# Kernel tuning notes

Measured on AMD Instinct MI355X. Metric: run time of the kernel, lower is better.

## Reference

```python
"""One-layer hybrid decoder trunk: parallel sliding-window GQA (with sinks) and HGRN2 branches, merged by per-channel sigmoid gates.

Inputs:
  x          (BATCH, SEQ, D_MODEL) float32 residual stream
  positions  (BATCH, SEQ) int32 token positions (rotary)
  per-layer parameters stacked on a leading DEPTH axis, plus a trunk-level
  HGRN2 lower-bound table (DEPTH + 1, HGRN_FORGET_WIDTH) and a final norm gain.
Output:
  (BATCH, SEQ, D_MODEL) final-RMSNorm'd residual stream.
"""
import jax, jax.numpy as jnp
from jax import lax
import numpy as np

D_MODEL = 2048
BATCH = 2
SEQ = 16384
DEPTH = 1

ATTN_HEADS = 16
ATTN_KV_HEADS = 4
ATTN_HEAD_DIM = 64
ATTN_GROUP = ATTN_HEADS // ATTN_KV_HEADS
ATTN_WIDTH = ATTN_HEADS * ATTN_HEAD_DIM
KV_WIDTH = ATTN_KV_HEADS * ATTN_HEAD_DIM
WINDOW = 128
ATTN_BLOCK = 128
ROPE_THETA = 10000.0

HGRN_WIDTH = D_MODEL // 2
HGRN_EXPAND = 128
HGRN_HEADS = HGRN_WIDTH // HGRN_EXPAND
HGRN_KEY_DIM = HGRN_EXPAND
HGRN_VALUE_DIM = HGRN_WIDTH // HGRN_HEADS
HGRN_FORGET_WIDTH = HGRN_HEADS * HGRN_KEY_DIM
HGRN_CHUNK = 64

NORM_EPS = 1e-6

IN_SPLITS = (
    ATTN_WIDTH,
    KV_WIDTH,
    KV_WIDTH,
    ATTN_WIDTH,
    HGRN_FORGET_WIDTH,
    HGRN_FORGET_WIDTH,
    HGRN_WIDTH,
    HGRN_WIDTH,
    D_MODEL,
    D_MODEL,
)
IN_WIDTH = int(sum(IN_SPLITS))
SPLIT_POINTS = tuple(int(s) for s in np.cumsum(IN_SPLITS)[:-1])


def rms_norm(x, gain):
    xf = x.astype(jnp.float32)
    y = xf * lax.rsqrt(jnp.mean(xf * xf, axis=-1, keepdims=True) + NORM_EPS)
    return (y * gain.astype(jnp.float32)).astype(x.dtype)


def rotary(x, positions):
    half = x.shape[-1] // 2
    inv_freq = ROPE_THETA ** (-jnp.arange(half, dtype=jnp.float32) / half)
    ang = positions.astype(jnp.float32)[..., None] * inv_freq
    cos = jnp.cos(ang)[:, :, None, :]
    sin = jnp.sin(ang)[:, :, None, :]
    xf = x.astype(jnp.float32)
    x1, x2 = xf[..., :half], xf[..., half:]
    return jnp.concatenate([x1 * cos - x2 * sin, x2 * cos + x1 * sin], axis=-1).astype(x.dtype)


def sliding_window_attention(q, k, v, sinks):
    B, T = q.shape[0], q.shape[1]
    nb = T // ATTN_BLOCK
    qb = q.reshape(B, nb, ATTN_BLOCK, ATTN_KV_HEADS, ATTN_GROUP, ATTN_HEAD_DIM)

    def with_prev(a):
        ab = a.reshape(B, nb, ATTN_BLOCK, ATTN_KV_HEADS, ATTN_HEAD_DIM)
        prev = jnp.pad(ab[:, :-1], ((0, 0), (1, 0), (0, 0), (0, 0), (0, 0)))
        return jnp.concatenate([prev, ab], axis=2)

    kb, vb = with_prev(k), with_prev(v)
    scores = jnp.einsum('bnqhgd,bnkhd->bnhgqk', qb, kb).astype(jnp.float32) * (ATTN_HEAD_DIM ** -0.5)
    q_pos = jnp.arange(ATTN_BLOCK)[:, None] + ATTN_BLOCK
    k_pos = jnp.arange(2 * ATTN_BLOCK)[None, :]
    rel = q_pos - k_pos
    band = (rel >= 0) & (rel < WINDOW)
    has_prev = (jnp.arange(nb) > 0)[:, None, None] | (k_pos >= ATTN_BLOCK)[None]
    mask = band[None] & has_prev
    scores = jnp.where(mask[None, :, None, None], scores, -jnp.inf)
    sink = jnp.broadcast_to(
        sinks.astype(jnp.float32).reshape(1, 1, ATTN_KV_HEADS, ATTN_GROUP, 1, 1),
        scores.shape[:-1] + (1,))
    probs = jax.nn.softmax(jnp.concatenate([scores, sink], axis=-1), axis=-1)[..., :-1]
    out = jnp.einsum('bnhgqk,bnkhd->bnqhgd', probs.astype(v.dtype), vb)
    return out.reshape(B, T, ATTN_WIDTH)


def hgrn2_chunked(q, k, v, log_f):
    B, T, H, dk = q.shape
    dv = v.shape[-1]
    nc = T // HGRN_CHUNK

    def to_chunks(a):
        return a.reshape(B, nc, HGRN_CHUNK, H, a.shape[-1]).transpose(1, 0, 2, 3, 4)

    qc, kc, vc = to_chunks(q), to_chunks(k), to_chunks(v)
    bc = jnp.cumsum(to_chunks(log_f), axis=2)
    causal = jnp.tril(jnp.ones((HGRN_CHUNK, HGRN_CHUNK), dtype=bool))[None, :, :, None, None]

    def step(S, inp):
        qt, kt, vt, bt = inp
        diff = bt[:, :, None] - bt[:, None, :]
        decay = jnp.exp(jnp.where(causal, diff, -jnp.inf))
        scores = jnp.einsum('bthd,bshd,btshd->bhts', qt, kt, decay)
        o_intra = jnp.einsum('bhts,bshv->bthv', scores, vt)
        o_inter = jnp.einsum('bthd,bhdv->bthv', qt * jnp.exp(bt), S)
        b_last = bt[:, -1]
        k_dec = kt * jnp.exp(b_last[:, None] - bt)
        S_new = jnp.exp(b_last)[..., None] * S + jnp.einsum('bshd,bshv->bhdv', k_dec, vt)
        return S_new, o_intra + o_inter

    S0 = jnp.zeros((B, H, dk, dv), dtype=jnp.float32)
    _, o = lax.scan(step, S0, (qc, kc, vc, bc))
    return o.transpose(1, 0, 2, 3, 4).reshape(B, T, H, dv)


def setup_inputs(seed: int = 0) -> dict:
    key = jax.random.key(seed)
    ks = jax.random.split(key, 11)
    f32 = jnp.float32
    x = jax.random.normal(ks[0], (BATCH, SEQ, D_MODEL), f32)
    positions = jnp.broadcast_to(jnp.arange(SEQ, dtype=jnp.int32), (BATCH, SEQ))
    norm_gain = 1.0 + 0.02 * jax.random.normal(ks[1], (DEPTH, D_MODEL), f32)
    w_in = jax.random.normal(ks[2], (DEPTH, D_MODEL, IN_WIDTH), f32) * D_MODEL ** -0.5
    attn_sinks = 0.5 * jax.random.normal(ks[3], (DEPTH, ATTN_HEADS), f32)
    hgrn_lower_bounds = 0.1 * jax.random.normal(ks[4], (DEPTH + 1, HGRN_FORGET_WIDTH), f32)
    hgrn_norm_gain = 1.0 + 0.02 * jax.random.normal(ks[5], (DEPTH, HGRN_HEADS, HGRN_VALUE_DIM), f32)
    w_attn_out = jax.random.normal(ks[6], (DEPTH, ATTN_WIDTH, D_MODEL), f32) * ATTN_WIDTH ** -0.5
    w_hgrn_out = jax.random.normal(ks[7], (DEPTH, HGRN_WIDTH, D_MODEL), f32) * HGRN_WIDTH ** -0.5
    w_o = jax.random.normal(ks[8], (DEPTH, D_MODEL, D_MODEL), f32) * D_MODEL ** -0.5
    final_norm_gain = 1.0 + 0.02 * jax.random.normal(ks[9], (D_MODEL,), f32)
    return {"x": x, "positions": positions, "norm_gain": norm_gain, "w_in": w_in,
            "attn_sinks": attn_sinks, "hgrn_lower_bounds": hgrn_lower_bounds,
            "hgrn_norm_gain": hgrn_norm_gain, "w_attn_out": w_attn_out,
            "w_hgrn_out": w_hgrn_out, "w_o": w_o, "final_norm_gain": final_norm_gain}


def reference(x, positions, norm_gain, w_in, attn_sinks, hgrn_lower_bounds, hgrn_norm_gain,
              w_attn_out, w_hgrn_out, w_o, final_norm_gain):
    B, T = x.shape[0], x.shape[1]
    lower_bounds = jnp.cumsum(jax.nn.softmax(hgrn_lower_bounds.astype(jnp.float32), axis=0), axis=0)
    for l in range(DEPTH):
        h = rms_norm(x, norm_gain[l])
        proj = h @ w_in[l]
        (aq, ak, av, a_gate, hq, hf, hi, h_gate, m_attn, m_hgrn) = jnp.split(proj, SPLIT_POINTS, axis=-1)

        aq = rotary(aq.reshape(B, T, ATTN_HEADS, ATTN_HEAD_DIM), positions)
        ak = rotary(ak.reshape(B, T, ATTN_KV_HEADS, ATTN_HEAD_DIM), positions)
        av = av.reshape(B, T, ATTN_KV_HEADS, ATTN_HEAD_DIM)
        attn = sliding_window_attention(aq, ak, av, attn_sinks[l])
        y_attn = (attn * jax.nn.silu(a_gate)) @ w_attn_out[l]

        lb = lower_bounds[l]
        hf32 = hf.astype(jnp.float32)
        forget = lb + (1.0 - lb) * jax.nn.sigmoid(hf32)
        log_f = jnp.log(forget)
        k_in = (1.0 - lb) * jax.nn.sigmoid(-hf32)
        q_r = jax.nn.silu(hq.astype(jnp.float32)) * (HGRN_KEY_DIM ** -0.5)
        heads_k = (B, T, HGRN_HEADS, HGRN_KEY_DIM)
        o = hgrn2_chunked(q_r.reshape(heads_k), k_in.reshape(heads_k),
                          hi.astype(jnp.float32).reshape(B, T, HGRN_HEADS, HGRN_VALUE_DIM),
                          log_f.reshape(heads_k))
        o = rms_norm(o, hgrn_norm_gain[l]).reshape(B, T, HGRN_WIDTH).astype(x.dtype)
        y_hgrn = (o * jax.nn.silu(h_gate)) @ w_hgrn_out[l]

        merged = jax.nn.sigmoid(m_attn) * y_attn + jax.nn.sigmoid(m_hgrn) * y_hgrn
        x = x + merged @ w_o[l]
    return rms_norm(x, final_norm_gain)
```

## Files before the change

kernel.hip:

```cpp
#include <hip/hip_runtime.h>
#include <hip/hip_cooperative_groups.h>
#include <cstdio>
namespace cg = cooperative_groups;

#define LAS __attribute__((address_space(3)))
typedef unsigned short bf16_t;
typedef short bf16x8 __attribute__((ext_vector_type(8)));
typedef float f32x4 __attribute__((ext_vector_type(4)));
typedef float f32x2 __attribute__((ext_vector_type(2)));
typedef unsigned u32x4 __attribute__((ext_vector_type(4)));
typedef unsigned u32x2 __attribute__((ext_vector_type(2)));

constexpr int NB = 2, NT = 16384, NTOK = NB * NT, DM = 2048, INW = 10752;
constexpr int OQ = 0, OKK = 1024, OV = 1280, OAG = 1536, OHQ = 2560, OHF = 3584, OHI = 4608, OHG = 5632, OMA = 6656, OMH = 8704;
constexpr int NCHUNK = NT / 64;
constexpr int NHU = NB * 8 * NCHUNK;
constexpr int NAU = NB * (NT / 128) * 4;

constexpr size_t WS_HA = 0;
constexpr size_t WS_WIN = WS_HA + (size_t)NTOK * DM * 2;
constexpr size_t WS_WAO = WS_WIN + (size_t)INW * DM * 2;
constexpr size_t WS_WHO = WS_WAO + (size_t)DM * 1024 * 2;
constexpr size_t WS_WO = WS_WHO + (size_t)DM * 1024 * 2;
constexpr size_t WS_PROJ = WS_WO + (size_t)DM * DM * 2;
constexpr size_t WS_ROPE = WS_PROJ + (size_t)NTOK * INW * 2;
constexpr size_t WS_AATT = WS_ROPE + (size_t)NTOK * 32 * 8;
constexpr size_t WS_AHGR = WS_AATT + (size_t)NTOK * 1024 * 2;
constexpr size_t WS_DTOT = WS_AHGR + (size_t)NTOK * 1024 * 2;
constexpr size_t WS_RSS = WS_DTOT + (size_t)NHU * 128 * 4;
constexpr size_t WS_END = WS_RSS + (size_t)NTOK * 32 * 4;

struct Params {
    const float* x; const int* pos; const float* norm_gain; const float* w_in; const float* sinks; const float* lbt;
    const float* hgain; const float* w_ao; const float* w_ho; const float* w_o; const float* fgain;
    float* out; unsigned char* ws;
};

__constant__ float c_inv_freq[32] = {
    1.0f, 0.749894261f, 0.562341332f, 0.421696514f, 0.316227764f, 0.237137377f, 0.177827939f, 0.133352131f, 0.100000001f, 0.0749894157f,
    0.0562341325f, 0.0421696529f, 0.0316227749f, 0.0237137377f, 0.0177827943f, 0.0133352149f, 0.00999999978f, 0.00749894185f,
    0.00562341325f, 0.00421696482f, 0.00316227763f, 0.00237137359f, 0.00177827943f, 0.00133352145f, 0.00100000005f, 0.000749894243f,
    0.000562341302f, 0.000421696517f, 0.000316227757f, 0.00023713737f, 0.00017782794f, 0.00013335215f};

__device__ __forceinline__ float bf2f(bf16_t b) { return __uint_as_float(((unsigned)b) << 16); }
__device__ __forceinline__ float bflo(unsigned w) { return __uint_as_float(w << 16); }
__device__ __forceinline__ float bfhi(unsigned w) { return __uint_as_float(w & 0xffff0000u); }
__device__ __forceinline__ unsigned cvt_pk_bf16(float lo, float hi) { unsigned r; asm volatile("v_cvt_pk_bf16_f32 %0, %1, %2" : "=v"(r) : "v"(lo), "v"(hi)); return r; }
__device__ __forceinline__ float fast_rcp(float x) { return __builtin_amdgcn_rcpf(x); }
__device__ __forceinline__ float sigmoidf_(float v) { return fast_rcp(1.0f + __expf(-v)); }
__device__ __forceinline__ float wave_sum(float v) {
#pragma unroll
    for (int o = 32; o > 0; o >>= 1) v += __shfl_xor(v, o);
    return v;
}
__device__ __forceinline__ bf16x8 mk8(unsigned a, unsigned b, unsigned c, unsigned d) { u32x4 w; w.x = a; w.y = b; w.z = c; w.w = d; return __builtin_bit_cast(bf16x8, w); }

namespace pg8 {
constexpr int BM = 256, BK = 64, HALF = 128, HTB = HALF * BK * 2, STAGE_BYTES = 8 * HTB, NXCD = 8, WGM = 8;
__host__ __device__ __forceinline__ int lds_byte(int r, int c) { const int st = (r >> 4) * 2 + (c >> 5), rr = r & 15, cc = c & 31, ob = rr * 64 + cc * 2; return st * 1024 + (ob ^ (((ob >> 9) & 1) << 5)); }
__host__ __device__ __forceinline__ void stage_rc(int b, int& R, int& C) { const int st = b / 1024, sb = b % 1024, swz = sb ^ (((sb >> 9) & 1) << 5); R = (st >> 1) * 16 + swz / 64; C = (st & 1) * 32 + (swz % 64) / 2; }
__host__ __device__ __forceinline__ int perm32(int rho) { const int n = rho >> 4, i = rho & 15; return 8 * (i >> 2) + 4 * n + (i & 3); }

struct Unit { int pm, pn, kind; };
struct Gemm { const bf16_t* A0; const bf16_t* B0; const bf16_t* A1; const bf16_t* B1; int M, N, K; };

struct StaticOrder {
    int nM, nN, nwg, G, c, dual;
    __device__ void init(int M, int N, int G_, int c_, int dual_) { nM = M / BM; nN = N / BM; nwg = nM * nN; G = G_; c = c_; dual = dual_; }
    __device__ bool next(int i, Unit& u) const {
        const int it = i >> dual;
        const long L = (long)it * G + c; if (L >= nwg) return false;
        int wgid = (int)L; { const int q = nwg / NXCD, r = nwg % NXCD, xcd = wgid % NXCD, off = wgid / NXCD; wgid = (xcd < r ? xcd * (q + 1) : r * (q + 1) + (xcd - r) * q) + off; }
        const int nig = WGM * nN, gid = wgid / nig, fm = gid * WGM, gsz = (nM - fm) < WGM ? (nM - fm) : WGM;
        u.pm = fm + ((wgid % nig) % gsz); u.pn = (wgid % nig) / gsz; u.kind = i & dual; return true;
    }
};

template <class Epi>
__device__ __forceinline__ void gemm_phase(LAS unsigned char* lds, const Gemm g, const StaticOrder& S, const Epi& E) {
    const int tid = threadIdx.x, wid = __builtin_amdgcn_readfirstlane(tid >> 6), lane = tid & 63, wr = wid >> 2, wc = wid & 3, fr = lane & 15, fq = lane >> 4;
    const int K = g.K, nt = K / BK;
    unsigned voffA[2], voffB[2];
#pragma unroll
    for (int i = 0; i < 2; ++i) { int R, C; stage_rc(tid * 16 + i * 8192, R, C); const int Rb = Epi::PERM ? ((R & ~31) + perm32(R & 31)) : R;
        voffA[i] = (unsigned)(R * K + C) * 2u; voffB[i] = (unsigned)(Rb * K + C) * 2u; }
    const size_t kstep = (size_t)(BK * 2);
    const size_t hstep = (size_t)HALF * K * 2;
    const size_t tstep = 2 * hstep;
    const unsigned ldsw = (unsigned)wid * 1024u;
    const int aoff = lds_byte(wr * 64 + fr, fq * 8), boff = lds_byte(wc * 32 + fr, fq * 8);
#define PG8_SA(b, h) (((b) * 2 + (h)) * HTB)
#define PG8_SB(b, h) ((4 + (b) * 2 + (h)) * HTB)
#define PG8_STAGE(bufoff, gbase, voff) do { _Pragma("unroll") for (int _i = 0; _i < 2; ++_i) \
        __builtin_amdgcn_global_load_lds((const unsigned*)((const char*)(gbase) + (voff)[_i]), (LAS unsigned*)(lds + (bufoff) + ldsw + _i * 8192), 16, 0, 0); } while (0)
#define PG8_LDA(dst, b, h) do { _Pragma("unroll") for (int m = 0; m < 4; ++m) _Pragma("unroll") for (int k = 0; k < 2; ++k) dst[m][k] = *(const LAS bf16x8*)(lds + PG8_SA(b, h) + aoff + m * 2048 + k * 1024); } while (0)
#define PG8_LDB(dst, b, h) do { _Pragma("unroll") for (int n = 0; n < 2; ++n) _Pragma("unroll") for (int k = 0; k < 2; ++k) dst[n][k] = *(const LAS bf16x8*)(lds + PG8_SB(b, h) + boff + n * 2048 + k * 1024); } while (0)
#define PG8_MMA(ai, bj, At, Bt) do { __builtin_amdgcn_s_setprio(1); _Pragma("unroll") for (int m = 0; m < 4; ++m) _Pragma("unroll") for (int n = 0; n < 2; ++n) _Pragma("unroll") for (int k = 0; k < 2; ++k) \
        acc[ai][bj][m][n] = __builtin_amdgcn_mfma_f32_16x16x32_bf16(Bt[n][k], At[m][k], acc[ai][bj][m][n], 0, 0, 0); __builtin_amdgcn_s_setprio(0); } while (0)
#define PG8_WAIT_V(n) asm volatile("s_waitcnt vmcnt(" #n ")" ::: "memory")
#define PG8_WAIT_L(n) asm volatile("s_waitcnt lgkmcnt(" #n ")" ::: "memory")
#define PG8_BAR __builtin_amdgcn_s_barrier()
#define PG8_SCHED __builtin_amdgcn_sched_barrier(0)
    Unit cur, nxt; int ui = 0;
    if (!S.next(0, cur)) return;
    f32x4 acc[2][2][4][2];
#pragma unroll
    for (int a = 0; a < 2; ++a)
#pragma unroll
        for (int b = 0; b < 2; ++b)
#pragma unroll
            for (int m = 0; m < 4; ++m)
#pragma unroll
                for (int n = 0; n < 2; ++n) acc[a][b][m][n] = (f32x4){0.f, 0.f, 0.f, 0.f};
    bf16x8 At[4][2], B0[2][2], B1[2][2];
    const char* cA = (const char*)(cur.kind ? g.A1 : g.A0) + (size_t)cur.pm * tstep; const char* cB = (const char*)(cur.kind ? g.B1 : g.B0) + (size_t)cur.pn * tstep;
    PG8_STAGE(PG8_SB(0, 0), cB, voffB); PG8_STAGE(PG8_SA(0, 0), cA, voffA); PG8_STAGE(PG8_SB(0, 1), cB + hstep, voffB); PG8_STAGE(PG8_SA(0, 1), cA + hstep, voffA);
    if (wr == 1) PG8_BAR;
    PG8_WAIT_V(4); PG8_BAR;
    PG8_STAGE(PG8_SB(1, 0), cB + kstep, voffB); PG8_STAGE(PG8_SA(1, 0), cA + kstep, voffA); PG8_STAGE(PG8_SB(1, 1), cB + hstep + kstep, voffB);
    PG8_WAIT_V(6); PG8_BAR;
    for (;;) {
        const bool has_next = S.next(ui + 1, nxt);
        const char* nA = has_next ? (const char*)(nxt.kind ? g.A1 : g.A0) + (size_t)nxt.pm * tstep : cA; const char* nB = has_next ? (const char*)(nxt.kind ? g.B1 : g.B0) + (size_t)nxt.pn * tstep : cB;
        for (int t = 0; t < nt; t += 2) {
            const bool last = (t == nt - 2);
            const char* a1 = cA + (size_t)(t + 1) * kstep;
            const char* a2 = last ? nA : cA + (size_t)(t + 2) * kstep; const char* b2 = last ? nB : cB + (size_t)(t + 2) * kstep;
            const char* a3 = a2 + kstep; const char* b3 = b2 + kstep;
            PG8_LDB(B0, 0, 0); PG8_SCHED; PG8_LDA(At, 0, 0); PG8_STAGE(PG8_SA(1, 1), a1 + hstep, voffA);
            PG8_WAIT_L(8); PG8_BAR; PG8_WAIT_L(0); PG8_MMA(0, 0, At, B0); PG8_BAR; PG8_SCHED;
            PG8_LDB(B1, 0, 1); PG8_STAGE(PG8_SB(0, 0), b2, voffB);
            PG8_BAR; PG8_WAIT_L(0); PG8_MMA(0, 1, At, B1); PG8_BAR;
            PG8_LDA(At, 0, 1); PG8_STAGE(PG8_SA(0, 0), a2, voffA);
            PG8_BAR; PG8_WAIT_L(0); PG8_MMA(1, 0, At, B0); PG8_BAR; PG8_SCHED;
            PG8_STAGE(PG8_SB(0, 1), b2 + hstep, voffB);
            PG8_WAIT_V(6); PG8_BAR; PG8_MMA(1, 1, At, B1); PG8_BAR;
            PG8_LDB(B0, 1, 0); PG8_SCHED; PG8_LDA(At, 1, 0); PG8_STAGE(PG8_SA(0, 1), a2 + hstep, voffA);
            PG8_WAIT_L(8); PG8_BAR; PG8_WAIT_L(0); PG8_MMA(0, 0, At, B0); PG8_BAR; PG8_SCHED;
            PG8_LDB(B1, 1, 1); PG8_STAGE(PG8_SB(1, 0), b3, voffB);
            PG8_BAR; PG8_WAIT_L(0); PG8_MMA(0, 1, At, B1); PG8_BAR;
            PG8_LDA(At, 1, 1); PG8_STAGE(PG8_SA(1, 0), a3, voffA);
            PG8_BAR; PG8_WAIT_L(0); PG8_MMA(1, 0, At, B0); PG8_BAR; PG8_SCHED;
            PG8_STAGE(PG8_SB(1, 1), b3 + hstep, voffB);
            PG8_WAIT_V(6); PG8_BAR; PG8_MMA(1, 1, At, B1); PG8_BAR;
        }
        const bool keep = E(acc, cur, wr, wc, fr, fq);
        if (!has_next) break;
        if (!keep) {
#pragma unroll
            for (int a = 0; a < 2; ++a)
#pragma unroll
                for (int b = 0; b < 2; ++b)
#pragma unroll
                    for (int m = 0; m < 4; ++m)
#pragma unroll
                        for (int n = 0; n < 2; ++n) acc[a][b][m][n] = (f32x4){0.f, 0.f, 0.f, 0.f};
        }
        cur = nxt; cA = nA; cB = nB; ++ui;
    }
    PG8_WAIT_V(0);
    if (wr == 0) PG8_BAR;
    PG8_BAR;
#undef PG8_SA
#undef PG8_SB
#undef PG8_STAGE
#undef PG8_LDA
#undef PG8_LDB
#undef PG8_MMA
#undef PG8_WAIT_V
#undef PG8_WAIT_L
#undef PG8_BAR
#undef PG8_SCHED
}
}

struct EpiProj {
    static constexpr bool PERM = true;
    bf16_t* O;
    __device__ __forceinline__ bool operator()(f32x4 (&acc)[2][2][4][2], const pg8::Unit& u, int wr, int wc, int fr, int fq) const {
        const int pn = u.pn;
        int mode = 0; float scale = 1.0f;
        if ((pn >= 6 && pn < 10) || (pn >= 22 && pn < 26)) mode = 1;
        else if (pn >= 10 && pn < 14) { mode = 1; scale = 0.08838834764831845f; }
        else if (pn >= 26) mode = 2;
        const int row0 = u.pm * 256 + wr * 64 + fr, col0 = pn * 256 + wc * 32 + 8 * fq;
#pragma unroll
        for (int ai = 0; ai < 2; ++ai)
#pragma unroll
            for (int m = 0; m < 4; ++m) { bf16_t* rowp = O + (size_t)(row0 + ai * 128 + m * 16) * INW + col0;
#pragma unroll
                for (int bj = 0; bj < 2; ++bj) { f32x4 v0 = acc[ai][bj][m][0], v1 = acc[ai][bj][m][1];
                    if (mode != 0) {
#pragma unroll
                        for (int j = 0; j < 4; ++j) { const float s0 = sigmoidf_(v0[j]), s1 = sigmoidf_(v1[j]);
                            v0[j] = (mode == 1) ? v0[j] * s0 * scale : s0; v1[j] = (mode == 1) ? v1[j] * s1 * scale : s1; }
                    }
                    u32x4 w; w.x = cvt_pk_bf16(v0[0], v0[1]); w.y = cvt_pk_bf16(v0[2], v0[3]); w.z = cvt_pk_bf16(v1[0], v1[1]); w.w = cvt_pk_bf16(v1[2], v1[3]);
                    *(u32x4*)(rowp + bj * 128) = w; } }
        return false;
    }
};
struct EpiMerge {
    static constexpr bool PERM = true;
    const bf16_t* proj; bf16_t* O;
    __device__ __forceinline__ bool operator()(f32x4 (&acc)[2][2][4][2], const pg8::Unit& u, int wr, int wc, int fr, int fq) const {
        const int row0 = u.pm * 256 + wr * 64 + fr, col0 = u.pn * 256 + wc * 32 + 8 * fq;
#pragma unroll
        for (int ai = 0; ai < 2; ++ai)
#pragma unroll
            for (int m = 0; m < 4; ++m) { const size_t r = (size_t)(row0 + ai * 128 + m * 16);
#pragma unroll
                for (int bj = 0; bj < 2; ++bj) { const int c = col0 + bj * 128;
                    const u32x4 g2 = *(const u32x4*)(proj + r * INW + OMH + c);
                    float s2[8] = {bflo(g2.x), bfhi(g2.x), bflo(g2.y), bfhi(g2.y), bflo(g2.z), bfhi(g2.z), bflo(g2.w), bfhi(g2.w)};
                    if (u.kind == 0) {
                        const u32x4 g1 = *(const u32x4*)(proj + r * INW + OMA + c);
                        float s1[8] = {bflo(g1.x), bfhi(g1.x), bflo(g1.y), bfhi(g1.y), bflo(g1.z), bfhi(g1.z), bflo(g1.w), bfhi(g1.w)};
#pragma unroll
                        for (int j = 0; j < 4; ++j) { acc[ai][bj][m][0][j] *= s1[j] * fast_rcp(fmaxf(s2[j], 1e-20f)); acc[ai][bj][m][1][j] *= s1[4 + j] * fast_rcp(fmaxf(s2[4 + j], 1e-20f)); }
                    } else {
                        const f32x4 v0 = acc[ai][bj][m][0], v1 = acc[ai][bj][m][1];
                        u32x4 w; w.x = cvt_pk_bf16(v0[0] * s2[0], v0[1] * s2[1]); w.y = cvt_pk_bf16(v0[2] * s2[2], v0[3] * s2[3]);
                        w.z = cvt_pk_bf16(v1[0] * s2[4], v1[1] * s2[5]); w.w = cvt_pk_bf16(v1[2] * s2[6], v1[3] * s2[7]);
                        *(u32x4*)(O + r * DM + c) = w;
                    } } }
        return u.kind == 0;
    }
};
struct EpiResid {
    static constexpr bool PERM = false;
    const float* X; float* O; float* rss;
    __device__ __forceinline__ bool operator()(f32x4 (&acc)[2][2][4][2], const pg8::Unit& u, int wr, int wc, int fr, int fq) const {
        const int row0 = u.pm * 256 + wr * 64 + fr, col0 = u.pn * 256 + wc * 32 + 4 * fq;
#pragma unroll
        for (int ai = 0; ai < 2; ++ai)
#pragma unroll
            for (int m = 0; m < 4; ++m) { const size_t r = (size_t)(row0 + ai * 128 + m * 16); float ss = 0.f;
#pragma unroll
                for (int bj = 0; bj < 2; ++bj)
#pragma unroll
                    for (int n = 0; n < 2; ++n) { const size_t o = r * DM + col0 + bj * 128 + n * 16;
                        f32x4 v = *(const f32x4*)(X + o) + acc[ai][bj][m][n];
                        ss += v[0] * v[0] + v[1] * v[1] + v[2] * v[2] + v[3] * v[3];
                        *(f32x4*)(O + o) = v; }
                ss += __shfl_xor(ss, 16); ss += __shfl_xor(ss, 32);
                if (fq == 0) rss[r * 32 + u.pn * 4 + wc] = ss; }
        return false;
    }
};

__device__ __forceinline__ void transpose_tile(const float* __restrict__ W, int K, int N, bf16_t* __restrict__ WT, int tile, float* tl  ) {
    const int ntn = N >> 6; const int k0 = (tile / ntn) * 64, n0 = (tile % ntn) * 64; const int tid = threadIdx.x;
    { const int k = tid >> 3, c = (tid & 7) * 8; const float* src = W + (size_t)(k0 + k) * N + n0 + c;
      const f32x4 a = *(const f32x4*)src, b = *(const f32x4*)(src + 4); float* d = tl + k * 65 + c;
      d[0] = a[0]; d[1] = a[1]; d[2] = a[2]; d[3] = a[3]; d[4] = b[0]; d[5] = b[1]; d[6] = b[2]; d[7] = b[3]; }
    __syncthreads();
    { const int n = tid >> 3, kc = (tid & 7) * 8; const float* s = tl + kc * 65 + n;
      u32x4 w; w.x = cvt_pk_bf16(s[0], s[65]); w.y = cvt_pk_bf16(s[130], s[195]); w.z = cvt_pk_bf16(s[260], s[325]); w.w = cvt_pk_bf16(s[390], s[455]);
      *(u32x4*)(WT + (size_t)(n0 + n) * K + k0 + kc) = w; }
    __syncthreads();
}

__device__ __forceinline__ void phase_prep(const Params& p, unsigned char* shm) {
    const int tid = threadIdx.x, wid = tid >> 6, lane = tid & 63;
    bf16_t* hA = (bf16_t*)(p.ws + WS_HA);
    for (int r = blockIdx.x * 8 + wid; r < NTOK; r += gridDim.x * 8) {
        const f32x4* xr = (const f32x4*)(p.x + (size_t)r * DM);
        f32x4 v[8]; float ss = 0.f;
#pragma unroll
        for (int i = 0; i < 8; ++i) { v[i] = xr[lane + 64 * i]; ss += v[i][0] * v[i][0] + v[i][1] * v[i][1] + v[i][2] * v[i][2] + v[i][3] * v[i][3]; }
        ss = wave_sum(ss);
        const float rstd = rsqrtf(ss * (1.0f / DM) + 1e-6f);
#pragma unroll
        for (int i = 0; i < 8; ++i) { const f32x4 g = ((const f32x4*)p.norm_gain)[lane + 64 * i];
            u32x2 w; w.x = cvt_pk_bf16(v[i][0] * rstd * g[0], v[i][1] * rstd * g[1]); w.y = cvt_pk_bf16(v[i][2] * rstd * g[2], v[i][3] * rstd * g[3]);
            *(u32x2*)(hA + (size_t)r * DM + (lane + 64 * i) * 4) = w; }
    }
    float* tl = (float*)shm;
    constexpr int T_IN = (DM / 64) * (INW / 64), T_AO = (1024 / 64) * (DM / 64), T_WO = (DM / 64) * (DM / 64);
    for (int t = blockIdx.x; t < T_IN + 2 * T_AO + T_WO; t += gridDim.x) {
        if (t < T_IN) transpose_tile(p.w_in, DM, INW, (bf16_t*)(p.ws + WS_WIN), t, tl);
        else if (t < T_IN + T_AO) transpose_tile(p.w_ao, 1024, DM, (bf16_t*)(p.ws + WS_WAO), t - T_IN, tl);
        else if (t < T_IN + 2 * T_AO) transpose_tile(p.w_ho, 1024, DM, (bf16_t*)(p.ws + WS_WHO), t - T_IN - T_AO, tl);
        else transpose_tile(p.w_o, DM, DM, (bf16_t*)(p.ws + WS_WO), t - T_IN - 2 * T_AO, tl);
    }
    f32x2* rope = (f32x2*)(p.ws + WS_ROPE);
    for (int idx = blockIdx.x * 512 + tid; idx < NTOK * 32; idx += gridDim.x * 512) {
        const int tok = idx >> 5, i = idx & 31;
        const float ang = (float)p.pos[tok] * c_inv_freq[i];
        const double a = (double)ang; const double kq = rint(a * 0.63661977236758134308);
        const double r = fma(-kq, 1.5707963267948966192, a) - kq * 6.123233995736766e-17;
        const double r2 = r * r;
        double sn = r2 * (-1.0 / 39916800.0) + (1.0 / 362880.0); sn = sn * r2 - (1.0 / 5040.0); sn = sn * r2 + (1.0 / 120.0); sn = sn * r2 - (1.0 / 6.0); sn = sn * r2 * r + r;
        double cs = r2 * (1.0 / 479001600.0) - (1.0 / 3628800.0); cs = cs * r2 + (1.0 / 40320.0); cs = cs * r2 - (1.0 / 720.0); cs = cs * r2 + (1.0 / 24.0); cs = cs * r2 - 0.5; cs = cs * r2 + 1.0;
        const int q = ((int)(long long)kq) & 3;
        const double c_ = (q == 0) ? cs : (q == 1) ? -sn : (q == 2) ? -cs : sn;
        const double s_ = (q == 0) ? sn : (q == 1) ? cs : (q == 2) ? -sn : -cs;
        f32x2 o; o.x = (float)c_; o.y = (float)s_; rope[idx] = o;
    }
}

constexpr int KS_STRIDE = 72;
constexpr int VT_STRIDE = 264;
__device__ __forceinline__ void attn_unit(const Params& p, unsigned char* shm, int unit) {
    const bf16_t* proj = (const bf16_t*)(p.ws + WS_PROJ);
    const f32x2* rope = (const f32x2*)(p.ws + WS_ROPE);
    bf16_t* Aatt = (bf16_t*)(p.ws + WS_AATT);
    bf16_t* Ks = (bf16_t*)shm;
    bf16_t* Vt = (bf16_t*)(shm + 256 * KS_STRIDE * 2);
    const int tid = threadIdx.x, wid = tid >> 6, lane = tid & 63, fr = lane & 15, fq = lane >> 4;
    const int kvh = unit & 3, blk = unit >> 2, n = blk & 127, b = blk >> 7;
    const int tq0 = b * NT + n * 128;
    const int tk0 = tq0 - 128;
    {
        const int key = tid & 255, hc = tid >> 8; const bool valid = (n > 0) || (key >= 128);
        u32x4 o1a = {0, 0, 0, 0}, o1b = {0, 0, 0, 0}, o2a = {0, 0, 0, 0}, o2b = {0, 0, 0, 0};
        if (valid) {
            const size_t tok = (size_t)(tk0 + key);
            const bf16_t* kp = proj + tok * INW + OKK + kvh * 64 + hc * 16;
            const u32x4 x1a = *(const u32x4*)kp, x1b = *(const u32x4*)(kp + 8), x2a = *(const u32x4*)(kp + 32), x2b = *(const u32x4*)(kp + 40);
            const f32x4* rp = (const f32x4*)(rope + tok * 32 + hc * 16);
            unsigned x1[8] = {x1a.x, x1a.y, x1a.z, x1a.w, x1b.x, x1b.y, x1b.z, x1b.w};
            unsigned x2[8] = {x2a.x, x2a.y, x2a.z, x2a.w, x2b.x, x2b.y, x2b.z, x2b.w};
            unsigned r1[8], r2[8];
#pragma unroll
            for (int i = 0; i < 8; ++i) { const f32x4 cs = rp[i];
                const float a0 = bflo(x1[i]), a1 = bfhi(x1[i]), b0 = bflo(x2[i]), b1 = bfhi(x2[i]);
                r1[i] = cvt_pk_bf16(a0 * cs[0] - b0 * cs[1], a1 * cs[2] - b1 * cs[3]);
                r2[i] = cvt_pk_bf16(b0 * cs[0] + a0 * cs[1], b1 * cs[2] + a1 * cs[3]); }
            o1a = (u32x4){r1[0], r1[1], r1[2], r1[3]}; o1b = (u32x4){r1[4], r1[5], r1[6], r1[7]};
            o2a = (u32x4){r2[0], r2[1], r2[2], r2[3]}; o2b = (u32x4){r2[4], r2[5], r2[6], r2[7]};
        }
        bf16_t* kd = Ks + key * KS_STRIDE + hc * 16;
        *(u32x4*)kd = o1a; *(u32x4*)(kd + 8) = o1b; *(u32x4*)(kd + 32) = o2a; *(u32x4*)(kd + 40) = o2b;
    }
    {
        const int kp = tid & 127, dc = tid >> 7; const bool valid = (n > 0) || (kp >= 64);
        u32x4 va0 = {0, 0, 0, 0}, va1 = {0, 0, 0, 0}, vb0 = {0, 0, 0, 0}, vb1 = {0, 0, 0, 0};
        if (valid) {
            const bf16_t* vp = proj + (size_t)(tk0 + 2 * kp) * INW + OV + kvh * 64 + dc * 16;
            va0 = *(const u32x4*)vp; va1 = *(const u32x4*)(vp + 8); vb0 = *(const u32x4*)(vp + INW); vb1 = *(const u32x4*)(vp + INW + 8);
        }
        const unsigned a[8] = {va0.x, va0.y, va0.z, va0.w, va1.x, va1.y, va1.z, va1.w};
        const unsigned c[8] = {vb0.x, vb0.y, vb0.z, vb0.w, vb1.x, vb1.y, vb1.z, vb1.w};
        unsigned* vd = (unsigned*)(Vt + (dc * 16) * VT_STRIDE + 2 * kp);
#pragma unroll
        for (int i = 0; i < 8; ++i) {
            vd[(2 * i) * (VT_STRIDE / 2)] = (a[i] & 0xffffu) | (c[i] << 16);
            vd[(2 * i + 1) * (VT_STRIDE / 2)] = (a[i] >> 16) | (c[i] & 0xffff0000u);
        }
    }
    __syncthreads();
    const int g = wid >> 1, hq = kvh * 4 + g;
    const float sink = p.sinks[hq];
    for (int qi = 0; qi < 4; ++qi) {
        const int qt = (wid & 1) * 4 + qi, iq = qt * 16 + fr; const size_t tq = (size_t)(tq0 + iq);
        bf16x8 qf0, qf1;
        {
            const bf16_t* qp = proj + tq * INW + OQ + hq * 64 + fq * 8;
            const u32x4 x1 = *(const u32x4*)qp, x2 = *(const u32x4*)(qp + 32);
            const f32x4* rp = (const f32x4*)(rope + tq * 32 + fq * 8);
            const unsigned a[4] = {x1.x, x1.y, x1.z, x1.w}, c[4] = {x2.x, x2.y, x2.z, x2.w}; unsigned r1[4], r2[4];
#pragma unroll
            for (int i = 0; i < 4; ++i) { const f32x4 cs = rp[i];
                const float a0 = bflo(a[i]) * 0.125f, a1 = bfhi(a[i]) * 0.125f, b0 = bflo(c[i]) * 0.125f, b1 = bfhi(c[i]) * 0.125f;
                r1[i] = cvt_pk_bf16(a0 * cs[0] - b0 * cs[1], a1 * cs[2] - b1 * cs[3]);
                r2[i] = cvt_pk_bf16(b0 * cs[0] + a0 * cs[1], b1 * cs[2] + a1 * cs[3]); }
// ... 125 lines not shown
    bf16_t* Qs = (bf16_t*)shm;
    bf16_t* Ks2 = (bf16_t*)(shm + 64 * H_STRIDE128 * 2);
    bf16_t* Vt = (bf16_t*)(shm + 2 * 64 * H_STRIDE128 * 2);
    bf16_t* St = (bf16_t*)(shm + 2 * 64 * H_STRIDE128 * 2 + 128 * H_STRIDE64 * 2);
    float* segsum = (float*)(shm + 2 * 64 * H_STRIDE128 * 2 + 128 * H_STRIDE64 * 2 + 128 * H_STRIDE128 * 2);
    float* eref = segsum + 512;
    float* part = eref + 128;
    const int tid = threadIdx.x, wid = tid >> 6, lane = tid & 63, fr = lane & 15, fq = lane >> 4;
    const int c = u & 255, sq = u >> 8, h = sq & 7, b = sq >> 3; const size_t r0 = (size_t)b * NT + (size_t)c * 64;
    const int d = tid & 127, seg = tid >> 7;
    f32x4 sv[8];
#pragma unroll
    for (int i = 0; i < 8; ++i) sv[i] = *(const f32x4*)(ST + (size_t)(tid + 512 * i) * 4);
    float bp[16], kk[16];
    hgrn_gates(p, proj, r0, h, d, seg, bp, kk);
    segsum[seg * 128 + d] = bp[15];
    { unsigned w[8];
#pragma unroll
      for (int i = 0; i < 8; ++i) { const unsigned lo = proj[(r0 + seg * 16 + 2 * i) * INW + OHI + h * 128 + d], hi = proj[(r0 + seg * 16 + 2 * i + 1) * INW + OHI + h * 128 + d]; w[i] = lo | (hi << 16); }
      bf16_t* vd = Vt + d * H_STRIDE64 + seg * 16; *(u32x4*)vd = (u32x4){w[0], w[1], w[2], w[3]}; *(u32x4*)(vd + 8) = (u32x4){w[4], w[5], w[6], w[7]}; }
    __syncthreads();
    float off = 0.f;
#pragma unroll
    for (int s2 = 0; s2 < 4; ++s2) { const float v = segsum[s2 * 128 + d]; if (s2 < seg) off += v; }
    const float bref = segsum[d] + segsum[128 + d];
    if (seg == 0) eref[d] = __expf(bref);
#pragma unroll
    for (int i = 0; i < 16; ++i) { const float bb = off + bp[i] - bref; const int t = seg * 16 + i;
        const float qv = bf2f(proj[(r0 + t) * INW + OHQ + h * 128 + d]);
        const unsigned qk = cvt_pk_bf16(qv * __expf(bb), kk[i] * __expf(-bb));
        Qs[t * H_STRIDE128 + d] = (bf16_t)(qk & 0xffffu); Ks2[t * H_STRIDE128 + d] = (bf16_t)(qk >> 16); }
    __syncthreads();
#pragma unroll
    for (int i = 0; i < 8; ++i) { const int idx = tid + 512 * i, v = idx >> 5, d4 = (idx & 31) * 4;
        const f32x4 er = *(const f32x4*)(eref + d4);
        u32x2 w; w.x = cvt_pk_bf16(sv[i][0] * er[0], sv[i][1] * er[1]); w.y = cvt_pk_bf16(sv[i][2] * er[2], sv[i][3] * er[3]);
        *(u32x2*)(St + v * H_STRIDE128 + d4) = w; }
    __syncthreads();
    const int tt = wid & 3, vh = wid >> 2;
    bf16x8 bq[4];
#pragma unroll
    for (int ks = 0; ks < 4; ++ks) bq[ks] = *(const bf16x8*)(Qs + (16 * tt + fr) * H_STRIDE128 + ks * 32 + fq * 8);
    f32x4 pa[4];
#pragma unroll
    for (int st = 0; st < 4; ++st) { pa[st] = (f32x4){0.f, 0.f, 0.f, 0.f};
        if (st <= tt) {
#pragma unroll
            for (int ks = 0; ks < 4; ++ks) { const bf16x8 a = *(const bf16x8*)(Ks2 + (16 * st + fr) * H_STRIDE128 + ks * 32 + fq * 8);
                pa[st] = __builtin_amdgcn_mfma_f32_16x16x32_bf16(a, bq[ks], pa[st], 0, 0, 0); }
#pragma unroll
            for (int j = 0; j < 4; ++j) { const int s_ = 16 * st + fq * 4 + j, t_ = 16 * tt + fr; pa[st][j] = (s_ <= t_) ? pa[st][j] : 0.f; }
        } }
    bf16x8 pf[2];
#pragma unroll
    for (int pp = 0; pp < 2; ++pp) pf[pp] = mk8(cvt_pk_bf16(pa[2 * pp][0], pa[2 * pp][1]), cvt_pk_bf16(pa[2 * pp][2], pa[2 * pp][3]), cvt_pk_bf16(pa[2 * pp + 1][0], pa[2 * pp + 1][1]), cvt_pk_bf16(pa[2 * pp + 1][2], pa[2 * pp + 1][3]));
    f32x4 o[4]; float ss = 0.f;
#pragma unroll
    for (int vt = 0; vt < 4; ++vt) { const int vrow = 16 * (vh * 4 + vt) + fr; o[vt] = (f32x4){0.f, 0.f, 0.f, 0.f};
#pragma unroll
        for (int pp = 0; pp < 2; ++pp) { const u32x2 lo = *(const u32x2*)(Vt + vrow * H_STRIDE64 + (2 * pp) * 16 + fq * 4), hi = *(const u32x2*)(Vt + vrow * H_STRIDE64 + (2 * pp + 1) * 16 + fq * 4);
            o[vt] = __builtin_amdgcn_mfma_f32_16x16x32_bf16(mk8(lo.x, lo.y, hi.x, hi.y), pf[pp], o[vt], 0, 0, 0); }
#pragma unroll
        for (int ks = 0; ks < 4; ++ks) { const bf16x8 a = *(const bf16x8*)(St + vrow * H_STRIDE128 + ks * 32 + fq * 8);
            o[vt] = __builtin_amdgcn_mfma_f32_16x16x32_bf16(a, bq[ks], o[vt], 0, 0, 0); }
        ss += o[vt][0] * o[vt][0] + o[vt][1] * o[vt][1] + o[vt][2] * o[vt][2] + o[vt][3] * o[vt][3]; }
    ss += __shfl_xor(ss, 16); ss += __shfl_xor(ss, 32);
    if (fq == 0) part[vh * 64 + 16 * tt + fr] = ss;
    __syncthreads();
    const float tot = part[16 * tt + fr] + part[64 + 16 * tt + fr];
    const float rstd = rsqrtf(tot * (1.0f / 128.0f) + 1e-6f);
    const size_t r = r0 + 16 * tt + fr;
#pragma unroll
    for (int vt = 0; vt < 4; ++vt) { const int col = h * 128 + 16 * (vh * 4 + vt) + fq * 4;
        const f32x4 gn = *(const f32x4*)(p.hgain + col);
        const u32x2 gt = *(const u32x2*)(proj + r * INW + OHG + col);
        u32x2 w; w.x = cvt_pk_bf16(o[vt][0] * rstd * gn[0] * bflo(gt.x), o[vt][1] * rstd * gn[1] * bfhi(gt.x)); w.y = cvt_pk_bf16(o[vt][2] * rstd * gn[2] * bflo(gt.y), o[vt][3] * rstd * gn[3] * bfhi(gt.y));
        *(u32x2*)(Ahg + r * 1024 + col) = w; }
    __syncthreads();
}

__device__ __forceinline__ void phase_final(const Params& p) {
    const int tid = threadIdx.x, wid = tid >> 6, lane = tid & 63;
    const float* rss = (const float*)(p.ws + WS_RSS);
    for (int r = blockIdx.x * 8 + wid; r < NTOK; r += gridDim.x * 8) {
        float ss = (lane < 32) ? rss[(size_t)r * 32 + lane] : 0.f;
        ss = wave_sum(ss);
        const float rstd = rsqrtf(ss * (1.0f / DM) + 1e-6f);
        f32x4* orow = (f32x4*)(p.out + (size_t)r * DM);
#pragma unroll
        for (int i = 0; i < 8; ++i) { const f32x4 g = ((const f32x4*)p.fgain)[lane + 64 * i]; f32x4 v = orow[lane + 64 * i];
            v[0] = v[0] * rstd * g[0]; v[1] = v[1] * rstd * g[1]; v[2] = v[2] * rstd * g[2]; v[3] = v[3] * rstd * g[3]; orow[lane + 64 * i] = v; }
    }
}

__global__ void __launch_bounds__(512, 2) fwd_megakernel(Params p) {
    extern __shared__ __attribute__((aligned(16))) unsigned char shm[];
    cg::grid_group grid = cg::this_grid();
    const int G = (int)gridDim.x, c = (int)blockIdx.x;
    phase_prep(p, shm);
    grid.sync();
    { pg8::Gemm g; g.A0 = (const bf16_t*)(p.ws + WS_HA); g.B0 = (const bf16_t*)(p.ws + WS_WIN); g.A1 = g.A0; g.B1 = g.B0; g.M = NTOK; g.N = INW; g.K = DM;
      pg8::StaticOrder S; S.init(NTOK, INW, G, c, 0); EpiProj E; E.O = (bf16_t*)(p.ws + WS_PROJ);
      pg8::gemm_phase<EpiProj>((LAS unsigned char*)shm, g, S, E); }
    grid.sync();
    for (int u = c; u < NAU; u += G) attn_unit(p, shm, u);
    for (int u = c; u < NHU; u += G) hgrn_local_unit(p, shm, u);
    grid.sync();
    hgrn_scan(p);
    grid.sync();
    for (int u = c; u < NHU; u += G) hgrn_out_unit(p, shm, u);
    grid.sync();
    { pg8::Gemm g; g.A0 = (const bf16_t*)(p.ws + WS_AATT); g.B0 = (const bf16_t*)(p.ws + WS_WAO); g.A1 = (const bf16_t*)(p.ws + WS_AHGR); g.B1 = (const bf16_t*)(p.ws + WS_WHO); g.M = NTOK; g.N = DM; g.K = 1024;
      pg8::StaticOrder S; S.init(NTOK, DM, G, c, 1); EpiMerge E; E.proj = (const bf16_t*)(p.ws + WS_PROJ); E.O = (bf16_t*)(p.ws + WS_HA);
      pg8::gemm_phase<EpiMerge>((LAS unsigned char*)shm, g, S, E); }
    grid.sync();
    { pg8::Gemm g; g.A0 = (const bf16_t*)(p.ws + WS_HA); g.B0 = (const bf16_t*)(p.ws + WS_WO); g.A1 = g.A0; g.B1 = g.B0; g.M = NTOK; g.N = DM; g.K = DM;
      pg8::StaticOrder S; S.init(NTOK, DM, G, c, 0); EpiResid E; E.X = p.x; E.O = p.out; E.rss = (float*)(p.ws + WS_RSS);
      pg8::gemm_phase<EpiResid>((LAS unsigned char*)shm, g, S, E); }
    grid.sync();
    phase_final(p);
}

extern "C" void kernel_launch(void* const* d_in, const int* in_sizes, int n_in, void* d_out, int out_size, void* d_ws, size_t ws_size, hipStream_t stream) {
    constexpr size_t kDynLds = pg8::STAGE_BYTES;
    static int grid_blocks = 0;
    if (grid_blocks == 0) {
        if (ws_size < WS_END) { fprintf(stderr, "kernel_launch: workspace too small: %zu < %zu\n", ws_size, (size_t)WS_END); grid_blocks = -1; return; }
        int dev = 0, cus = 0, per_cu = 0;
        (void)hipGetDevice(&dev);
        (void)hipDeviceGetAttribute(&cus, hipDeviceAttributeMultiprocessorCount, dev);
        if (hipFuncSetAttribute((const void*)fwd_megakernel, hipFuncAttributeMaxDynamicSharedMemorySize, (int)kDynLds) != hipSuccess) { fprintf(stderr, "kernel_launch: hipFuncSetAttribute failed\n"); grid_blocks = -1; return; }
        if (hipOccupancyMaxActiveBlocksPerMultiprocessor(&per_cu, (const void*)fwd_megakernel, 512, kDynLds) != hipSuccess || per_cu < 1) { fprintf(stderr, "kernel_launch: occupancy query failed (%d)\n", per_cu); (void)hipGetLastError(); grid_blocks = -1; return; }
        if (per_cu > 1) per_cu = 1;
        grid_blocks = cus * per_cu;
    }
    if (grid_blocks < 0) return;
    Params p{};
    p.x = (const float*)d_in[0]; p.pos = (const int*)d_in[1]; p.norm_gain = (const float*)d_in[2]; p.w_in = (const float*)d_in[3]; p.sinks = (const float*)d_in[4];
    p.lbt = (const float*)d_in[5]; p.hgain = (const float*)d_in[6]; p.w_ao = (const float*)d_in[7]; p.w_ho = (const float*)d_in[8]; p.w_o = (const float*)d_in[9];
    p.fgain = (const float*)d_in[10]; p.out = (float*)d_out; p.ws = (unsigned char*)d_ws;
    void* args[] = {&p};
    hipError_t e = hipLaunchCooperativeKernel((const void*)fwd_megakernel, dim3(grid_blocks), dim3(512), args, kDynLds, stream);
    if (e != hipSuccess) fprintf(stderr, "cooperative launch failed: %s (grid %d)\n", hipGetErrorString(e), grid_blocks);
}
```

Before: 3.109 ms.

## Store pre-norm residual as bf16, transpose weights per wave, add phase-repeat probes

The residual GEMM epilogue now writes the pre-norm sum as bf16 into a scratch buffer instead of fp32 into the output. It uses a permuted B layout so each lane owns 8 contiguous columns. The final norm phase reads that bf16 buffer and writes fp32 output once, which cuts the read-modify-write traffic on the output. Weight transposes move from block-wide LDS tiles with syncthreads to per-wave register transposes using 64-deep strided loads. The change also adds REP macros, all set to 1, for repeating phases as timing probes; storing the residual as bf16 before normalisation adds rounding error.

```diff
diff --git a/kernel.hip b/kernel.hip
--- a/kernel.hip
+++ b/kernel.hip
@@ -65,10 +65,11 @@
 struct Gemm { const bf16_t* A0; const bf16_t* B0; const bf16_t* A1; const bf16_t* B1; int M, N, K; };
 
 struct StaticOrder {
-    int nM, nN, nwg, G, c, dual;
-    __device__ void init(int M, int N, int G_, int c_, int dual_) { nM = M / BM; nN = N / BM; nwg = nM * nN; G = G_; c = c_; dual = dual_; }
+    int nM, nN, nwg, G, c, dual, R, reps;
+    __device__ void init(int M, int N, int G_, int c_, int dual_, int reps_ = 1) { nM = M / BM; nN = N / BM; nwg = nM * nN; G = G_; c = c_; dual = dual_; R = (nwg + G - 1) / G; reps = reps_; }
     __device__ bool next(int i, Unit& u) const {
-        const int it = i >> dual;
+        if (i >= reps * (R << dual)) return false;
+        const int it = (i >> dual) % R;
         const long L = (long)it * G + c; if (L >= nwg) return false;
         int wgid = (int)L; { const int q = nwg / NXCD, r = nwg % NXCD, xcd = wgid % NXCD, off = wgid / NXCD; wgid = (xcd < r ? xcd * (q + 1) : r * (q + 1) + (xcd - r) * q) + off; }
         const int nig = WGM * nN, gid = wgid / nig, fm = gid * WGM, gsz = (nM - fm) < WGM ? (nM - fm) : WGM;
@@ -228,37 +229,36 @@
     }
 };
 struct EpiResid {
-    static constexpr bool PERM = false;
-    const float* X; float* O; float* rss;
+    static constexpr bool PERM = true;
+    const float* X; bf16_t* O; float* rss;
     __device__ __forceinline__ bool operator()(f32x4 (&acc)[2][2][4][2], const pg8::Unit& u, int wr, int wc, int fr, int fq) const {
-        const int row0 = u.pm * 256 + wr * 64 + fr, col0 = u.pn * 256 + wc * 32 + 4 * fq;
+        const int row0 = u.pm * 256 + wr * 64 + fr, col0 = u.pn * 256 + wc * 32 + 8 * fq;
 #pragma unroll
         for (int ai = 0; ai < 2; ++ai)
 #pragma unroll
             for (int m = 0; m < 4; ++m) { const size_t r = (size_t)(row0 + ai * 128 + m * 16); float ss = 0.f;
 #pragma unroll
-                for (int bj = 0; bj < 2; ++bj)
-#pragma unroll
-                    for (int n = 0; n < 2; ++n) { const size_t o = r * DM + col0 + bj * 128 + n * 16;
-                        f32x4 v = *(const f32x4*)(X + o) + acc[ai][bj][m][n];
-                        ss += v[0] * v[0] + v[1] * v[1] + v[2] * v[2] + v[3] * v[3];
-                        *(f32x4*)(O + o) = v; }
+                for (int bj = 0; bj < 2; ++bj) { const size_t o = r * DM + col0 + bj * 128;
+                    const f32x4 v0 = *(const f32x4*)(X + o) + acc[ai][bj][m][0], v1 = *(const f32x4*)(X + o + 4) + acc[ai][bj][m][1];
+                    ss += v0[0] * v0[0] + v0[1] * v0[1] + v0[2] * v0[2] + v0[3] * v0[3] + v1[0] * v1[0] + v1[1] * v1[1] + v1[2] * v1[2] + v1[3] * v1[3];
+                    u32x4 w; w.x = cvt_pk_bf16(v0[0], v0[1]); w.y = cvt_pk_bf16(v0[2], v0[3]); w.z = cvt_pk_bf16(v1[0], v1[1]); w.w = cvt_pk_bf16(v1[2], v1[3]);
+                    *(u32x4*)(O + o) = w; }
                 ss += __shfl_xor(ss, 16); ss += __shfl_xor(ss, 32);
                 if (fq == 0) rss[r * 32 + u.pn * 4 + wc] = ss; }
         return false;
     }
 };
 
-__device__ __forceinline__ void transpose_tile(const float* __restrict__ W, int K, int N, bf16_t* __restrict__ WT, int tile, float* tl  ) {
-    const int ntn = N >> 6; const int k0 = (tile / ntn) * 64, n0 = (tile % ntn) * 64; const int tid = threadIdx.x;
-    { const int k = tid >> 3, c = (tid & 7) * 8; const float* src = W + (size_t)(k0 + k) * N + n0 + c;
-      const f32x4 a = *(const f32x4*)src, b = *(const f32x4*)(src + 4); float* d = tl + k * 65 + c;
-      d[0] = a[0]; d[1] = a[1]; d[2] = a[2]; d[3] = a[3]; d[4] = b[0]; d[5] = b[1]; d[6] = b[2]; d[7] = b[3]; }
-    __syncthreads();
-    { const int n = tid >> 3, kc = (tid & 7) * 8; const float* s = tl + kc * 65 + n;
-      u32x4 w; w.x = cvt_pk_bf16(s[0], s[65]); w.y = cvt_pk_bf16(s[130], s[195]); w.z = cvt_pk_bf16(s[260], s[325]); w.w = cvt_pk_bf16(s[390], s[455]);
-      *(u32x4*)(WT + (size_t)(n0 + n) * K + k0 + kc) = w; }
-    __syncthreads();
+__device__ __forceinline__ void transpose_tile_wave(const float* __restrict__ W, int K, int N, bf16_t* __restrict__ WT, int tile, int lane) {
+    const int ntn = N >> 6; const int k0 = (tile / ntn) * 64, n0 = (tile % ntn) * 64;
+    const float* src = W + (size_t)k0 * N + n0 + lane;
+    float v[64];
+#pragma unroll
+    for (int i = 0; i < 64; ++i) v[i] = src[(size_t)i * N];
+    bf16_t* dst = WT + (size_t)(n0 + lane) * K + k0;
+#pragma unroll
+    for (int i = 0; i < 8; ++i) { u32x4 w; w.x = cvt_pk_bf16(v[8 * i], v[8 * i + 1]); w.y = cvt_pk_bf16(v[8 * i + 2], v[8 * i + 3]); w.z = cvt_pk_bf16(v[8 * i + 4], v[8 * i + 5]); w.w = cvt_pk_bf16(v[8 * i + 6], v[8 * i + 7]);
+        *(u32x4*)(dst + 8 * i) = w; }
 }
 
 __device__ __forceinline__ void phase_prep(const Params& p, unsigned char* shm) {
@@ -276,13 +276,12 @@
             u32x2 w; w.x = cvt_pk_bf16(v[i][0] * rstd * g[0], v[i][1] * rstd * g[1]); w.y = cvt_pk_bf16(v[i][2] * rstd * g[2], v[i][3] * rstd * g[3]);
             *(u32x2*)(hA + (size_t)r * DM + (lane + 64 * i) * 4) = w; }
     }
-    float* tl = (float*)shm;
     constexpr int T_IN = (DM / 64) * (INW / 64), T_AO = (1024 / 64) * (DM / 64), T_WO = (DM / 64) * (DM / 64);
-    for (int t = blockIdx.x; t < T_IN + 2 * T_AO + T_WO; t += gridDim.x) {
-        if (t < T_IN) transpose_tile(p.w_in, DM, INW, (bf16_t*)(p.ws + WS_WIN), t, tl);
-        else if (t < T_IN + T_AO) transpose_tile(p.w_ao, 1024, DM, (bf16_t*)(p.ws + WS_WAO), t - T_IN, tl);
-        else if (t < T_IN + 2 * T_AO) transpose_tile(p.w_ho, 1024, DM, (bf16_t*)(p.ws + WS_WHO), t - T_IN - T_AO, tl);
-        else transpose_tile(p.w_o, DM, DM, (bf16_t*)(p.ws + WS_WO), t - T_IN - 2 * T_AO, tl);
+    for (int t = blockIdx.x * 8 + wid; t < T_IN + 2 * T_AO + T_WO; t += gridDim.x * 8) {
+        if (t < T_IN) transpose_tile_wave(p.w_in, DM, INW, (bf16_t*)(p.ws + WS_WIN), t, lane);
+        else if (t < T_IN + T_AO) transpose_tile_wave(p.w_ao, 1024, DM, (bf16_t*)(p.ws + WS_WAO), t - T_IN, lane);
+        else if (t < T_IN + 2 * T_AO) transpose_tile_wave(p.w_ho, 1024, DM, (bf16_t*)(p.ws + WS_WHO), t - T_IN - T_AO, lane);
+        else transpose_tile_wave(p.w_o, DM, DM, (bf16_t*)(p.ws + WS_WO), t - T_IN - 2 * T_AO, lane);
     }
     f32x2* rope = (f32x2*)(p.ws + WS_ROPE);
     for (int idx = blockIdx.x * 512 + tid; idx < NTOK * 32; idx += gridDim.x * 512) {
@@ -574,17 +573,29 @@
 __device__ __forceinline__ void phase_final(const Params& p) {
     const int tid = threadIdx.x, wid = tid >> 6, lane = tid & 63;
     const float* rss = (const float*)(p.ws + WS_RSS);
+    const bf16_t* xn = (const bf16_t*)(p.ws + WS_AATT);
     for (int r = blockIdx.x * 8 + wid; r < NTOK; r += gridDim.x * 8) {
+        u32x4 xv[4];
+#pragma unroll
+        for (int i = 0; i < 4; ++i) xv[i] = *(const u32x4*)(xn + (size_t)r * DM + (lane + 64 * i) * 8);
         float ss = (lane < 32) ? rss[(size_t)r * 32 + lane] : 0.f;
         ss = wave_sum(ss);
         const float rstd = rsqrtf(ss * (1.0f / DM) + 1e-6f);
-        f32x4* orow = (f32x4*)(p.out + (size_t)r * DM);
-#pragma unroll
-        for (int i = 0; i < 8; ++i) { const f32x4 g = ((const f32x4*)p.fgain)[lane + 64 * i]; f32x4 v = orow[lane + 64 * i];
-            v[0] = v[0] * rstd * g[0]; v[1] = v[1] * rstd * g[1]; v[2] = v[2] * rstd * g[2]; v[3] = v[3] * rstd * g[3]; orow[lane + 64 * i] = v; }
-    }
-}
-
+        float* orow = p.out + (size_t)r * DM;
+#pragma unroll
+        for (int i = 0; i < 4; ++i) { const int c0 = (lane + 64 * i) * 8;
+            const f32x4 g0 = *(const f32x4*)(p.fgain + c0), g1 = *(const f32x4*)(p.fgain + c0 + 4);
+            f32x4 a, b; a[0] = bflo(xv[i].x) * rstd * g0[0]; a[1] = bfhi(xv[i].x) * rstd * g0[1]; a[2] = bflo(xv[i].y) * rstd * g0[2]; a[3] = bfhi(xv[i].y) * rstd * g0[3];
+            b[0] = bflo(xv[i].z) * rstd * g1[0]; b[1] = bfhi(xv[i].z) * rstd * g1[1]; b[2] = bflo(xv[i].w) * rstd * g1[2]; b[3] = bfhi(xv[i].w) * rstd * g1[3];
+            *(f32x4*)(orow + c0) = a; *(f32x4*)(orow + c0 + 4) = b; }
+    }
+}
+
+#define REP1 1
+#define REP2 1
+#define REP4 1
+#define REP5 1
+#define REP6 1
 __global__ void __launch_bounds__(512, 2) fwd_megakernel(Params p) {
     extern __shared__ __attribute__((aligned(16))) unsigned char shm[];
     cg::grid_group grid = cg::this_grid();
@@ -592,22 +603,23 @@
     phase_prep(p, shm);
     grid.sync();
     { pg8::Gemm g; g.A0 = (const bf16_t*)(p.ws + WS_HA); g.B0 = (const bf16_t*)(p.ws + WS_WIN); g.A1 = g.A0; g.B1 = g.B0; g.M = NTOK; g.N = INW; g.K = DM;
-      pg8::StaticOrder S; S.init(NTOK, INW, G, c, 0); EpiProj E; E.O = (bf16_t*)(p.ws + WS_PROJ);
+      pg8::StaticOrder S; S.init(NTOK, INW, G, c, 0, REP1); EpiProj E; E.O = (bf16_t*)(p.ws + WS_PROJ);
       pg8::gemm_phase<EpiProj>((LAS unsigned char*)shm, g, S, E); }
     grid.sync();
+    for (int rep = 0; rep < REP2; ++rep) {
     for (int u = c; u < NAU; u += G) attn_unit(p, shm, u);
-    for (int u = c; u < NHU; u += G) hgrn_local_unit(p, shm, u);
+    for (int u = c; u < NHU; u += G) hgrn_local_unit(p, shm, u); }
     grid.sync();
     hgrn_scan(p);
     grid.sync();
-    for (int u = c; u < NHU; u += G) hgrn_out_unit(p, shm, u);
+    for (int rep = 0; rep < REP4; ++rep) for (int u = c; u < NHU; u += G) hgrn_out_unit(p, shm, u);
     grid.sync();
     { pg8::Gemm g; g.A0 = (const bf16_t*)(p.ws + WS_AATT); g.B0 = (const bf16_t*)(p.ws + WS_WAO); g.A1 = (const bf16_t*)(p.ws + WS_AHGR); g.B1 = (const bf16_t*)(p.ws + WS_WHO); g.M = NTOK; g.N = DM; g.K = 1024;
-      pg8::StaticOrder S; S.init(NTOK, DM, G, c, 1); EpiMerge E; E.proj = (const bf16_t*)(p.ws + WS_PROJ); E.O = (bf16_t*)(p.ws + WS_HA);
+      pg8::StaticOrder S; S.init(NTOK, DM, G, c, 1, REP5); EpiMerge E; E.proj = (const bf16_t*)(p.ws + WS_PROJ); E.O = (bf16_t*)(p.ws + WS_HA);
       pg8::gemm_phase<EpiMerge>((LAS unsigned char*)shm, g, S, E); }
     grid.sync();
     { pg8::Gemm g; g.A0 = (const bf16_t*)(p.ws + WS_HA); g.B0 = (const bf16_t*)(p.ws + WS_WO); g.A1 = g.A0; g.B1 = g.B0; g.M = NTOK; g.N = DM; g.K = DM;
-      pg8::StaticOrder S; S.init(NTOK, DM, G, c, 0); EpiResid E; E.X = p.x; E.O = p.out; E.rss = (float*)(p.ws + WS_RSS);
+      pg8::StaticOrder S; S.init(NTOK, DM, G, c, 0, REP6); EpiResid E; E.X = p.x; E.O = (bf16_t*)(p.ws + WS_AATT); E.rss = (float*)(p.ws + WS_RSS);
       pg8::gemm_phase<EpiResid>((LAS unsigned char*)shm, g, S, E); }
     grid.sync();
     phase_final(p);
```

Result: no change. 3.084 ms (-0.8%).
